# Optimization experiments

Measured on AMD Instinct MI355X. Metric: run time of the kernel, lower is better.

Reference implementation:

```python
import jax, jax.numpy as jnp
from jax import lax

D_MODEL = 1024
BATCH = 4
SEQ = 4096
DEPTH = 2

GRID_W = 64
CTX_LEN = 256
EPS = 1e-6
ROPE_BASE = 10000.0

CONV_CH = 256
CONV_K = 31
RET_HEADS = 4
RET_DK = 64
RET_DV = 64
RET_CHUNK = 64
MLA_HEADS = 8
MLA_Q_RANK = 256
MLA_KV_RANK = 128
MLA_NOPE = 64
MLA_ROPE = 32
MLA_V = 64
D_MIX = CONV_CH + RET_HEADS * RET_DV + MLA_HEADS * MLA_V
PROJ_SIZES = (2 * CONV_CH, RET_HEADS * RET_DK, RET_HEADS * RET_DK, RET_HEADS * RET_DV, RET_HEADS * RET_DV,
              MLA_Q_RANK, MLA_KV_RANK, MLA_ROPE)
D_IN = 2 * CONV_CH + 2 * RET_HEADS * RET_DK + 2 * RET_HEADS * RET_DV + MLA_Q_RANK + MLA_KV_RANK + MLA_ROPE
D_FF = ((8 * D_MODEL // 3 + 255) // 256) * 256
ATTN_BLOCK = 128


def rmsnorm(x, g):
    xf = x.astype(jnp.float32)
    y = xf * lax.rsqrt(jnp.mean(xf * xf, axis=-1, keepdims=True) + EPS)
    return (y * g.astype(jnp.float32)).astype(x.dtype)


def layernorm(x, g, b):
    xf = x.astype(jnp.float32)
    mu = jnp.mean(xf, axis=-1, keepdims=True)
    var = jnp.mean(jnp.square(xf - mu), axis=-1, keepdims=True)
    y = (xf - mu) * lax.rsqrt(var + EPS)
    return (y * g.astype(jnp.float32) + b.astype(jnp.float32)).astype(x.dtype)


def modulate(h, shift, scale):
    return h * (1.0 + scale[:, None, :]) + shift[:, None, :]


def _rotate_half_axis(x, pos):
    f = x.shape[-1] // 2
    inv = ROPE_BASE ** (-jnp.arange(f, dtype=jnp.float32) / f)
    ang = pos.astype(jnp.float32)[:, None] * inv[None, :]
    cos = jnp.cos(ang)[None, :, None, :]
    sin = jnp.sin(ang)[None, :, None, :]
    xf = x.astype(jnp.float32)
    x1, x2 = xf[..., :f], xf[..., f:]
    return jnp.concatenate([x1 * cos - x2 * sin, x1 * sin + x2 * cos], axis=-1).astype(x.dtype)


def rope_2d(x, row, col):
    h = x.shape[-1] // 2
    return jnp.concatenate([_rotate_half_axis(x[..., :h], row), _rotate_half_axis(x[..., h:], col)], axis=-1)


def split_proj(p):
    B, T, _ = p.shape
    parts = []
    off = 0
    for s in PROJ_SIZES:
        parts.append(p[..., off:off + s])
        off += s
    a, q, k, v, g, cq, ckv, kr = parts
    q = q.reshape(B, T, RET_HEADS, RET_DK)
    k = k.reshape(B, T, RET_HEADS, RET_DK) * (RET_DK ** -0.5)
    v = v.reshape(B, T, RET_HEADS, RET_DV)
    return a, q, k, v, g, cq, ckv, kr


def conv_module(a, w_dw, b_dw, ln_g, ln_b):
    u, gt = jnp.split(a, 2, axis=-1)
    y = u * jax.nn.sigmoid(gt)
    y = lax.conv_general_dilated(y, w_dw[:, None, :], window_strides=(1,),
                                 padding=[(CONV_K // 2, CONV_K // 2)],
                                 dimension_numbers=('NWC', 'WIO', 'NWC'),
                                 feature_group_count=CONV_CH) + b_dw
    return jax.nn.silu(layernorm(y, ln_g, ln_b))


def retention_dir(q, k, v, log_g, s0, strict):
    B, T, H, DK = q.shape
    DV = v.shape[-1]
    C = RET_CHUNK
    N = T // C

    def chunks(t):
        return t.astype(jnp.float32).reshape(B, N, C, H, t.shape[-1]).transpose(1, 0, 3, 2, 4)

    qc, kc, vc = chunks(q), chunks(k), chunks(v)
    lg = log_g.astype(jnp.float32)[:, None]
    idx = jnp.arange(C, dtype=jnp.float32)
    diff = idx[:, None] - idx[None, :]
    mask = (diff > 0) if strict else (diff >= 0)
    dmat = jnp.where(mask[None], jnp.exp(lg[:, :, None] * jnp.maximum(diff, 0.0)[None]), 0.0)
    xi = jnp.exp(lg * (idx + 1.0))[:, :, None]
    zeta = jnp.exp(lg * (C - 1.0 - idx))[:, :, None]
    g_chunk = jnp.exp(lg * C)[:, :, None]

    def step(s, inp):
        qi, ki, vi = inp
        inner = jnp.einsum('bhcd,bhmd->bhcm', qi, ki) * dmat
        o = jnp.einsum('bhcm,bhmv->bhcv', inner, vi) + jnp.einsum('bhcd,bhdv->bhcv', qi, s) * xi
        s = s * g_chunk + jnp.einsum('bhmd,bhmv->bhdv', ki * zeta, vi)
        return s, o

    s, o = lax.scan(step, s0, (qc, kc, vc))
    o = o.transpose(1, 0, 3, 2, 4).reshape(B, T, H, DV)
    return o, s


def retention_bidir(q, k, v, log_g, s_fwd, s_bwd):
    o_f, sf = retention_dir(q, k, v, log_g[0], s_fwd, False)
    o_b, sb = retention_dir(q[:, ::-1], k[:, ::-1], v[:, ::-1], log_g[1], s_bwd, True)
    return o_f + o_b[:, ::-1], sf, sb


def retention_final_states(k, v, log_g):
    T = k.shape[1]
    pos = jnp.arange(T, dtype=jnp.float32)
    lg = log_g.astype(jnp.float32)
    wf = jnp.exp(lg[0][None, :] * (T - 1.0 - pos)[:, None])
    wb = jnp.exp(lg[1][None, :] * pos[:, None])
    kf = k.astype(jnp.float32)
    vf = v.astype(jnp.float32)
    sf = jnp.einsum('bthd,th,bthv->bhdv', kf, wf, vf)
    sb = jnp.einsum('bthd,th,bthv->bhdv', kf, wb, vf)
    return sf, sb


def head_groupnorm(o, g):
    B, T, H, DV = o.shape
    mu = jnp.mean(o, axis=-1, keepdims=True)
    var = jnp.mean(jnp.square(o - mu), axis=-1, keepdims=True)
    y = ((o - mu) * lax.rsqrt(var + EPS)).reshape(B, T, H * DV)
    return y * g.astype(jnp.float32)


def mla_q(cq, q_norm_g, w_uq, row, col):
    B, T, _ = cq.shape
    q = (rmsnorm(cq, q_norm_g) @ w_uq).reshape(B, T, MLA_HEADS, MLA_NOPE + MLA_ROPE)
    q_nope, q_rope = q[..., :MLA_NOPE], q[..., MLA_NOPE:]
    if row is not None:
        q_rope = rope_2d(q_rope, row, col)
    return jnp.concatenate([q_nope, q_rope], axis=-1)


def mla_kv(ckv, kr, kv_norm_g, w_ukv, row, col):
    B, T, _ = ckv.shape
    kv = (rmsnorm(ckv, kv_norm_g) @ w_ukv).reshape(B, T, MLA_HEADS, MLA_NOPE + MLA_V)
    k_nope, v = kv[..., :MLA_NOPE], kv[..., MLA_NOPE:]
    kr = kr[:, :, None, :]
    if row is not None:
        kr = rope_2d(kr, row, col)
    k = jnp.concatenate([k_nope, jnp.broadcast_to(kr, (B, T, MLA_HEADS, MLA_ROPE))], axis=-1)
    return k, v


def block_attention(q, k, v):
    B, T, H, dq = q.shape
    dv = v.shape[-1]
    nb = T // ATTN_BLOCK
    scale = dq ** -0.5
    qb = q.reshape(B, nb, ATTN_BLOCK, H, dq).transpose(1, 0, 2, 3, 4)

    def one(qi):
        s = jnp.einsum('bqhd,bkhd->bhqk', qi, k).astype(jnp.float32) * scale
        p = jax.nn.softmax(s, axis=-1).astype(v.dtype)
        return jnp.einsum('bhqk,bkhd->bqhd', p, v)

    o = lax.map(one, qb)
    return o.transpose(1, 0, 2, 3, 4).reshape(B, T, H * dv)


def mixer_out(a, o_ret, g, att, conv_w, conv_b, conv_ln_g, conv_ln_b, ret_gn_g, w_out):
    y_conv = conv_module(a, conv_w, conv_b, conv_ln_g, conv_ln_b)
    y_ret = head_groupnorm(o_ret, ret_gn_g).astype(g.dtype) * jax.nn.silu(g)
    return jnp.concatenate([y_conv, y_ret, att], axis=-1) @ w_out


def swiglu(h, w1, w2):
    u, gt = jnp.split(h @ w1, 2, axis=-1)
    return (jax.nn.silu(gt) * u) @ w2


def setup_inputs(seed: int = 0) -> dict:
    key = jax.random.key(seed)
    ks = iter(jax.random.split(key, 32))
    L = DEPTH

    def nrm(shape, scale):
        return jax.random.normal(next(ks), shape, jnp.float32) * scale

    def gain(n):
        return 1.0 + nrm((L, n), 0.02)

    base = jnp.log1p(-jnp.power(2.0, -5.0 - jnp.arange(RET_HEADS, dtype=jnp.float32)))
    return {
        "x": nrm((BATCH, SEQ, D_MODEL), 1.0),
        "c": nrm((BATCH, D_MODEL), 1.0),
        "ctx": nrm((BATCH, CTX_LEN, D_MODEL), 1.0),
        "c_ctx": nrm((D_MODEL,), 1.0),
        "mod_w": nrm((L, D_MODEL, 6 * D_MODEL), 0.5 * D_MODEL ** -0.5),
        "mod_b": nrm((L, 6 * D_MODEL), 0.02),
        "pre1_g": gain(D_MODEL),
        "post1_g": gain(D_MODEL),
        "pre2_g": gain(D_MODEL),
        "post2_g": gain(D_MODEL),
        "w_in": nrm((L, D_MODEL, D_IN), D_MODEL ** -0.5),
        "conv_w": nrm((L, CONV_K, CONV_CH), CONV_K ** -0.5),
        "conv_b": nrm((L, CONV_CH), 0.02),
        "conv_ln_g": gain(CONV_CH),
        "conv_ln_b": nrm((L, CONV_CH), 0.02),
        "ret_log_decay": base[None, None, :] * jnp.exp(nrm((L, 2, RET_HEADS), 0.1)),
        "ret_gn_g": gain(RET_HEADS * RET_DV),
        "mla_q_norm_g": gain(MLA_Q_RANK),
        "mla_w_uq": nrm((L, MLA_Q_RANK, MLA_HEADS * (MLA_NOPE + MLA_ROPE)), MLA_Q_RANK ** -0.5),
        "mla_kv_norm_g": gain(MLA_KV_RANK),
        "mla_w_ukv": nrm((L, MLA_KV_RANK, MLA_HEADS * (MLA_NOPE + MLA_V)), MLA_KV_RANK ** -0.5),
        "w_out": nrm((L, D_MIX, D_MODEL), D_MIX ** -0.5),
        "ffn_w_in": nrm((L, D_MODEL, 2 * D_FF), D_MODEL ** -0.5),
        "ffn_w_out": nrm((L, D_FF, D_MODEL), D_FF ** -0.5),
    }


def reference(x, c, ctx, c_ctx, mod_w, mod_b, pre1_g, post1_g, pre2_g, post2_g, w_in, conv_w, conv_b,
              conv_ln_g, conv_ln_b, ret_log_decay, ret_gn_g, mla_q_norm_g, mla_w_uq, mla_kv_norm_g, mla_w_ukv,
              w_out, ffn_w_in, ffn_w_out):
    B, T, _ = x.shape
    ROWS = T // GRID_W
    row = jnp.repeat(jnp.arange(ROWS, dtype=jnp.int32), GRID_W)
    col = jnp.tile(jnp.arange(GRID_W, dtype=jnp.int32), ROWS)
    xc = ctx
    for l in range(DEPTH):
        last = l == DEPTH - 1
        sh1, sc1, g1, sh2, sc2, g2 = jnp.split(jax.nn.silu(c) @ mod_w[l] + mod_b[l], 6, axis=-1)
        csh1, csc1, cg1, csh2, csc2, cg2 = jnp.split(jax.nn.silu(c_ctx)[None] @ mod_w[l] + mod_b[l], 6, axis=-1)

        pl = modulate(rmsnorm(x, pre1_g[l]), sh1, sc1) @ w_in[l]
        pc = modulate(rmsnorm(xc, pre1_g[l]), csh1, csc1) @ w_in[l]
        aL, qL, kL, vL, gL, cqL, ckvL, krL = split_proj(pl)
        aC, qC, kC, vC, gC, cqC, ckvC, krC = split_proj(pc)

        lgd = ret_log_decay[l]
        if last:
            sf, sb = retention_final_states(kC, vC, lgd)
        else:
            zeros = jnp.zeros((B, RET_HEADS, RET_DK, RET_DV), jnp.float32)
            oC_ret, sf, sb = retention_bidir(qC, kC, vC, lgd, zeros, zeros)
        oL_ret, _, _ = retention_bidir(rope_2d(qL, row, col), rope_2d(kL, row, col), vL, lgd, sf, sb)

        kmC, vmC = mla_kv(ckvC, krC, mla_kv_norm_g[l], mla_w_ukv[l], None, None)
        kmL, vmL = mla_kv(ckvL, krL, mla_kv_norm_g[l], mla_w_ukv[l], row, col)
        qmL = mla_q(cqL, mla_q_norm_g[l], mla_w_uq[l], row, col)
        attL = block_attention(qmL, jnp.concatenate([kmC, kmL], axis=1), jnp.concatenate([vmC, vmL], axis=1))

        yL = mixer_out(aL, oL_ret, gL, attL, conv_w[l], conv_b[l], conv_ln_g[l], conv_ln_b[l], ret_gn_g[l], w_out[l])
        x = x + g1[:, None, :] * rmsnorm(yL, post1_g[l])
        if not last:
            qmC = mla_q(cqC, mla_q_norm_g[l], mla_w_uq[l], None, None)
            attC = block_attention(qmC, kmC, vmC)
            yC = mixer_out(aC, oC_ret, gC, attC, conv_w[l], conv_b[l], conv_ln_g[l], conv_ln_b[l], ret_gn_g[l], w_out[l])
            xc = xc + cg1[:, None, :] * rmsnorm(yC, post1_g[l])

        hL = swiglu(modulate(rmsnorm(x, pre2_g[l]), sh2, sc2), ffn_w_in[l], ffn_w_out[l])
        x = x + g2[:, None, :] * rmsnorm(hL, post2_g[l])
        if not last:
            hC = swiglu(modulate(rmsnorm(xc, pre2_g[l]), csh2, csc2), ffn_w_in[l], ffn_w_out[l])
            xc = xc + cg2[:, None, :] * rmsnorm(hC, post2_g[l])
    return x
```

## Files before the change

### kernel.hip

```cpp
#include <hip/hip_runtime.h>
#include <hip/hip_cooperative_groups.h>
#include <stdint.h>
#include <cstdio>
namespace cg = cooperative_groups;

typedef unsigned short bf16_t;
typedef __attribute__((ext_vector_type(8))) short bf16x8;
typedef __attribute__((ext_vector_type(16))) float f32x16;
typedef __attribute__((ext_vector_type(4))) unsigned u32x4;

#define DEV __device__ __forceinline__
#define MFMA(a, b, c) __builtin_amdgcn_mfma_f32_32x32x16_bf16((a), (b), (c), 0, 0, 0)

constexpr int DM = 1024;
constexpr int NB = 4;
constexpr int SEQ = 4096;
constexpr int CTXL = 256;
constexpr int NL = NB * SEQ;
constexpr int NC = NB * CTXL;
constexpr int MR = NL + NC;
constexpr int DIN = 1952;
constexpr int PST = 2048;
constexpr int DFF = 2816;
constexpr int SKV = CTXL + SEQ;
constexpr float EPSF = 1e-6f;

constexpr size_t WT_WIN = 0;
constexpr size_t WT_WOUT = WT_WIN + (size_t)2048 * 1024 * 2;
constexpr size_t WT_FIN = WT_WOUT + (size_t)1024 * 1024 * 2;
constexpr size_t WT_FOUT = WT_FIN + (size_t)5632 * 1024 * 2;
constexpr size_t WT_UQ = WT_FOUT + (size_t)1024 * 2816 * 2;
constexpr size_t WT_UKV = WT_UQ + (size_t)1024 * 256 * 2;
constexpr size_t OFF_MODV = WT_UKV + (size_t)1024 * 128 * 2;
constexpr size_t OFF_TAB16 = OFF_MODV + (size_t)2 * 5 * 6144 * 4;
constexpr size_t OFF_TAB8 = OFF_TAB16 + (size_t)64 * 16 * 8;
constexpr size_t OFF_XC = OFF_TAB8 + (size_t)64 * 8 * 8;
constexpr size_t OFF_R1 = OFF_XC + (size_t)NC * DM * 4;
constexpr size_t OFF_P = OFF_R1;
constexpr size_t OFF_KTF = OFF_P + (size_t)MR * PST * 2;
constexpr size_t OFF_KTB = OFF_KTF + (size_t)256 * MR * 2;
constexpr size_t OFF_VRT = OFF_KTB + (size_t)256 * MR * 2;
constexpr size_t OFF_ACT = OFF_R1;
constexpr size_t R1_SIZE = (size_t)MR * DFF * 2;
constexpr size_t OFF_R2 = OFF_R1 + R1_SIZE;
constexpr size_t OFF_ST = OFF_R2;
constexpr size_t OFF_QM = OFF_ST + (size_t)2 * 4 * 4 * 68 * 4096 * 2;
constexpr size_t OFF_QC = OFF_QM + (size_t)NB * 8 * SEQ * 96 * 2;
constexpr size_t OFF_KM = OFF_QC + (size_t)NB * 8 * CTXL * 96 * 2;
constexpr size_t OFF_VT = OFF_KM + (size_t)NB * 8 * SKV * 96 * 2;
constexpr size_t R2_SIZE = (OFF_VT + (size_t)NB * 8 * 64 * SKV * 2) - OFF_R2;
constexpr size_t OFF_Y = OFF_R2;
constexpr size_t OFF_ABUF = OFF_R2 + (size_t)MR * DM * 2;
constexpr size_t OFF_UBUF = OFF_ABUF;
static_assert((size_t)2 * 4 * 4 * 68 * 4096 * 4 <= (size_t)MR * DM * 2, "UBUF");
constexpr size_t OFF_CAT = OFF_R2 + R2_SIZE;
constexpr size_t WS_TOTAL = OFF_CAT + (size_t)MR * DM * 2;
static_assert(OFF_VRT + (size_t)256 * MR * 2 <= OFF_R1 + R1_SIZE, "R1 overflow");
static_assert(OFF_ABUF + (size_t)MR * DM * 2 <= OFF_R2 + R2_SIZE, "R2 overflow");
constexpr size_t OFF_BAR = WS_TOTAL;
constexpr int TILE_CNT_WORDS = 4 * 136 * 64;
constexpr size_t OFF_RSP = OFF_BAR + 163840;
static_assert((size_t)(3456 + TILE_CNT_WORDS) * 4 <= 163840, "counter region");
static_assert(OFF_RSP + (size_t)MR * 12 * 4 <= (size_t)256 * 1024 * 1024, "ws overflow");

struct Params {
  const float *x, *c, *ctx, *c_ctx, *mod_w, *mod_b, *pre1_g, *post1_g, *pre2_g, *post2_g, *w_in, *conv_w, *conv_b,
      *conv_ln_g, *conv_ln_b, *ret_log_decay, *ret_gn_g, *mla_q_norm_g, *mla_w_uq, *mla_kv_norm_g, *mla_w_ukv, *w_out,
      *ffn_w_in, *ffn_w_out;
  float* out;
  unsigned char* ws;
  int ph_lo, ph_hi;
};

typedef __bf16 bf16v2_t __attribute__((ext_vector_type(2)));
typedef float f32v2_t __attribute__((ext_vector_type(2)));
DEV unsigned cvtpk(float lo, float hi) {
  f32v2_t v = {lo, hi};
  bf16v2_t b = __builtin_convertvector(v, bf16v2_t);
  return __builtin_bit_cast(unsigned, b);
}
DEV int otid() {
  int t;
  asm volatile("v_mov_b32 %0, %1" : "=v"(t) : "v"((int)threadIdx.x));
  return t;
}
DEV float bf2f(bf16_t u) { return __uint_as_float(((unsigned)u) << 16); }
DEV float bflo(unsigned u) { return __uint_as_float(u << 16); }
DEV float bfhi(unsigned u) { return __uint_as_float(u & 0xffff0000u); }
DEV float siluf(float x) { return x / (1.f + __expf(-x)); }
DEV float wave_sum(float v) {
  v += __shfl_xor(v, 32);
  v += __shfl_xor(v, 16);
  v += __shfl_xor(v, 8);
  v += __shfl_xor(v, 4);
  v += __shfl_xor(v, 2);
  v += __shfl_xor(v, 1);
  return v;
}
DEV int nloc(int reg, int hh) { return (reg & 3) + 8 * (reg >> 2) + 4 * hh; }
DEV void zero16(f32x16& a) {
#pragma unroll
  for (int i = 0; i < 16; i++) a[i] = 0.f;
}

DEV void gemm_main(const bf16_t* __restrict__ A, int lda, const bf16_t* __restrict__ Bt, int ldb, int nk, int m0,
                   int n0, unsigned char* smem, f32x16 (&acc)[2][2]) {
  const int tid = otid(), lane = tid & 63, w = tid >> 6;
  const int wm = w & 1, wn = w >> 1, r = lane & 31, hh = lane >> 5;
  const int lc = tid & 7, lr = tid >> 3;
  const bf16_t* ga = A + (size_t)(m0 + lr) * lda + lc * 8;
  const bf16_t* gb = Bt + (size_t)(n0 + lr) * ldb + lc * 8;
  const size_t sa32 = (size_t)32 * lda, sb32 = (size_t)32 * ldb;
  uint4 xa0, xa1, xa2, xa3, xb0, xb1, xb2, xb3;
  uint4 ya0, ya1, ya2, ya3, yb0, yb1, yb2, yb3;
#define GLOAD(P, ko)                                  \
  P##a0 = *(const uint4*)(ga + (ko));                 \
  P##a1 = *(const uint4*)(ga + sa32 + (ko));          \
  P##a2 = *(const uint4*)(ga + 2 * sa32 + (ko));      \
  P##a3 = *(const uint4*)(ga + 3 * sa32 + (ko));      \
  P##b0 = *(const uint4*)(gb + (ko));                 \
  P##b1 = *(const uint4*)(gb + sb32 + (ko));          \
  P##b2 = *(const uint4*)(gb + 2 * sb32 + (ko));      \
  P##b3 = *(const uint4*)(gb + 3 * sb32 + (ko));
#define LWRITE(P, buf)                                              \
  *(uint4*)(smem + (buf) * 16384 + wofs) = P##a0;                   \
  *(uint4*)(smem + (buf) * 16384 + wofs + 4096) = P##a1;            \
  *(uint4*)(smem + (buf) * 16384 + wofs + 8192) = P##a2;            \
  *(uint4*)(smem + (buf) * 16384 + wofs + 12288) = P##a3;           \
  *(uint4*)(smem + 32768 + (buf) * 16384 + wofs) = P##b0;           \
  *(uint4*)(smem + 32768 + (buf) * 16384 + wofs + 4096) = P##b1;    \
  *(uint4*)(smem + 32768 + (buf) * 16384 + wofs + 8192) = P##b2;    \
  *(uint4*)(smem + 32768 + (buf) * 16384 + wofs + 12288) = P##b3;
#define FRAG(s, A0, A1, B0, B1)                                   \
  {                                                               \
    const int ch = ((2 * (s) + hh) ^ rsw) << 4;                   \
    A0 = *(const bf16x8*)(cB + aoff + ch);                        \
    A1 = *(const bf16x8*)(cB + aoff + 4096 + ch);                 \
    B0 = *(const bf16x8*)(cA + boff + ch);                        \
    B1 = *(const bf16x8*)(cA + boff + 4096 + ch);                 \
  }
#define MM(A0, A1, B0, B1)                \
  acc[0][0] = MFMA(A0, B0, acc[0][0]);    \
  acc[0][1] = MFMA(A0, B1, acc[0][1]);    \
  acc[1][0] = MFMA(A1, B0, acc[1][0]);    \
  acc[1][1] = MFMA(A1, B1, acc[1][1]);
#define COMPUTE(buf)                                              \
  {                                                               \
    const unsigned char* cA = smem + (buf) * 16384;               \
    const unsigned char* cB = smem + 32768 + (buf) * 16384;       \
    bf16x8 pa0, pa1, pb0, pb1, qa0, qa1, qb0, qb1;                \
    FRAG(0, pa0, pa1, pb0, pb1)                                   \
    FRAG(1, qa0, qa1, qb0, qb1)                                   \
    MM(pa0, pa1, pb0, pb1)                                        \
    FRAG(2, pa0, pa1, pb0, pb1)                                   \
    MM(qa0, qa1, qb0, qb1)                                        \
    FRAG(3, qa0, qa1, qb0, qb1)                                   \
    MM(pa0, pa1, pb0, pb1)                                        \
    MM(qa0, qa1, qb0, qb1)                                        \
    __builtin_amdgcn_sched_group_barrier(0x100, 8, 0);            \
    __builtin_amdgcn_sched_group_barrier(0x008, 4, 0);            \
    __builtin_amdgcn_sched_group_barrier(0x100, 4, 0);            \
    __builtin_amdgcn_sched_group_barrier(0x008, 4, 0);            \
    __builtin_amdgcn_sched_group_barrier(0x100, 4, 0);            \
    __builtin_amdgcn_sched_group_barrier(0x008, 8, 0);            \
  }
  const int wofs = lr * 128 + ((lc ^ ((lr >> 1) & 7)) << 4);
  const int rsw = (r >> 1) & 7;
  const int aoff = (wn * 64 + r) * 128;
  const int boff = (wm * 64 + r) * 128;
  GLOAD(y, 0)
  GLOAD(x, 64)
  LWRITE(y, 0)
#pragma unroll
  for (int ni = 0; ni < 2; ni++)
#pragma unroll
    for (int mi = 0; mi < 2; mi++) zero16(acc[ni][mi]);
  __syncthreads();
  for (int kt = 0; kt < nk; kt += 2) {
    if (kt + 2 < nk) { GLOAD(y, (kt + 2) * 64) }
    __builtin_amdgcn_sched_barrier(0);
    __builtin_amdgcn_s_setprio(1);
    COMPUTE(0)
    __builtin_amdgcn_s_setprio(0);
    __builtin_amdgcn_sched_barrier(0);
    LWRITE(x, 1)
    __syncthreads();
    if (kt + 3 < nk) { GLOAD(x, (kt + 3) * 64) }
    __builtin_amdgcn_sched_barrier(0);
    __builtin_amdgcn_s_setprio(1);
    COMPUTE(1)
    __builtin_amdgcn_s_setprio(0);
    __builtin_amdgcn_sched_barrier(0);
    if (kt + 2 < nk) { LWRITE(y, 0) }
    __syncthreads();
  }
#undef GLOAD
#undef LWRITE
#undef COMPUTE
#undef FRAG
#undef MM
}

DEV void store4(bf16_t* dst, float a, float b, float c, float d) {
  uint2 v;
  v.x = cvtpk(a, b);
  v.y = cvtpk(c, d);
  *(uint2*)dst = v;
}

template <bool WT>
DEV void epi_plain(f32x16 (&acc)[2][2], bf16_t* C, int ldc, int m0, int n0, unsigned char* smem) {
  const int tid = otid(), lane = tid & 63, w = tid >> 6;
  const int wm = w & 1, wn = w >> 1, r = lane & 31, hh = lane >> 5;
#pragma unroll
  for (int ni = 0; ni < 2; ni++)
#pragma unroll
    for (int mi = 0; mi < 2; mi++) {
      unsigned char* dst = smem + (wm * 64 + mi * 32 + r) * 272 + (wn * 64 + ni * 32 + 4 * hh) * 2;
#pragma unroll
      for (int q = 0; q < 4; q++) {
        uint2 v;
        v.x = cvtpk(acc[ni][mi][4 * q], acc[ni][mi][4 * q + 1]);
        v.y = cvtpk(acc[ni][mi][4 * q + 2], acc[ni][mi][4 * q + 3]);
        *(uint2*)(dst + 16 * q) = v;
      }
    }
  __syncthreads();
#pragma unroll
  for (int i = 0; i < 8; i++) {
    const int idx = tid + 256 * i;
    const int row = idx >> 4, ch = idx & 15;
    const u32x4 v = *(const u32x4*)(smem + row * 272 + ch * 16);
    bf16_t* gp = C + (size_t)(m0 + row) * ldc + n0 + ch * 8;
    if (WT) {
      asm volatile("global_store_dwordx4 %0, %1, off sc1\n\ts_nop 1" ::"v"(gp), "v"(v) : "memory");
    } else {
      *(u32x4*)gp = v;
    }
  }
  __syncthreads();
}

DEV void epi_swiglu(f32x16 (&acc)[2][2], bf16_t* Act, int m0, int n0, unsigned char* smem) {
  const int tid = otid(), lane = tid & 63, w = tid >> 6;
  const int wm = w & 1, wn = w >> 1, r = lane & 31, hh = lane >> 5;
#pragma unroll
  for (int mi = 0; mi < 2; mi++) {
    unsigned char* dst = smem + (wm * 64 + mi * 32 + r) * 144 + (wn * 32 + 4 * hh) * 2;
#pragma unroll
    for (int q = 0; q < 4; q++) {
      float o[4];
// ... 298 lines not shown
#pragma unroll
  for (int qt = 0; qt < QT; qt++) {
    zero16(O[0][qt]);
    zero16(O[1][qt]);
    mrow[qt] = -1e30f;
    lrow[qt] = 0.f;
  }
  const int vdv0 = tid >> 3, vc = tid & 7;
  const int kap = (r & 0x13) | ((r & 4) << 1) | ((r & 8) >> 1);
  const int ntiles = nkeys >> 6;
  uint4 rk0, rk1, rk2, rv0, rv1;
  const bf16_t* vg0 = Vb + (size_t)vdv0 * SKV + vc * 8;
  const bf16_t* vg1 = Vb + (size_t)(vdv0 + 32) * SKV + vc * 8;
  {
    const uint4* kg = (const uint4*)(Kb);
    rk0 = kg[tid];
    rk1 = kg[tid + 256];
    rk2 = kg[tid + 512];
    rv0 = *(const uint4*)(vg0);
    rv1 = *(const uint4*)(vg1);
  }
  int kwo0, kwo1, kwo2;
  {
    int ci = tid, key = ci / 12, c = ci - key * 12;
    kwo0 = key * 208 + c * 16;
    ci = tid + 256; key = ci / 12; c = ci - key * 12;
    kwo1 = key * 208 + c * 16;
    ci = tid + 512; key = ci / 12; c = ci - key * 12;
    kwo2 = key * 208 + c * 16;
  }
  const int vwo = vdv0 * 128 + ((vc ^ ((vdv0 >> 1) & 7)) << 4);
  *(uint4*)(smem + kwo0) = rk0;
  *(uint4*)(smem + kwo1) = rk1;
  *(uint4*)(smem + kwo2) = rk2;
  *(uint4*)(smem + 13312 + vwo) = rv0;
  *(uint4*)(smem + 13312 + vwo + 4096) = rv1;
#pragma unroll
  for (int qt = 0; qt < QT; qt++)
#pragma unroll
    for (int s = 0; s < 6; s++) asm volatile("" ::"v"(qf[qt][s]));
  __syncthreads();
  const int rsw = (r >> 1) & 7;
  for (int kt = 0; kt < ntiles; kt++) {
    const int cur = kt & 1;
    if (kt + 1 < ntiles) {
      const uint4* kg = (const uint4*)(Kb + (size_t)(kt + 1) * 64 * 96);
      rk0 = kg[tid];
      rk1 = kg[tid + 256];
      rk2 = kg[tid + 512];
      rv0 = *(const uint4*)(vg0 + (kt + 1) * 64);
      rv1 = *(const uint4*)(vg1 + (kt + 1) * 64);
    }
    __builtin_amdgcn_sched_barrier(0);
    const unsigned char* Kl = smem + cur * 21504;
    const unsigned char* Vl = Kl + 13312;
    f32x16 S[2][QT];
#pragma unroll
    for (int qt = 0; qt < QT; qt++) {
      zero16(S[0][qt]);
      zero16(S[1][qt]);
    }
#pragma unroll
    for (int s = 0; s < 6; s++) {
      const bf16x8 k0 = *(const bf16x8*)(Kl + kap * 208 + (2 * s + hh) * 16);
      const bf16x8 k1 = *(const bf16x8*)(Kl + (32 + kap) * 208 + (2 * s + hh) * 16);
#pragma unroll
      for (int qt = 0; qt < QT; qt++) {
        S[0][qt] = MFMA(k0, qf[qt][s], S[0][qt]);
        S[1][qt] = MFMA(k1, qf[qt][s], S[1][qt]);
      }
    }
    bf16x8 pf[QT][4];
#pragma unroll
    for (int qt = 0; qt < QT; qt++) {
      float mx = S[0][qt][0];
#pragma unroll
      for (int i = 1; i < 16; i++) mx = fmaxf(mx, S[0][qt][i]);
#pragma unroll
      for (int i = 0; i < 16; i++) mx = fmaxf(mx, S[1][qt][i]);
      mx = fmaxf(mx, __shfl_xor(mx, 32));
      if (__any(mx > mrow[qt] + 8.f)) {
        const float mnew = fmaxf(mrow[qt], mx);
        const float alpha = __builtin_amdgcn_exp2f(mrow[qt] - mnew);
        mrow[qt] = mnew;
        lrow[qt] *= alpha;
#pragma unroll
        for (int i = 0; i < 16; i++) {
          O[0][qt][i] *= alpha;
          O[1][qt][i] *= alpha;
        }
      }
      const float mcur = mrow[qt];
      float sum = 0.f;
#pragma unroll
      for (int mt = 0; mt < 2; mt++)
#pragma unroll
        for (int i = 0; i < 16; i++) {
          const float pv = __builtin_amdgcn_exp2f(S[mt][qt][i] - mcur);
          S[mt][qt][i] = pv;
          sum += pv;
        }
      lrow[qt] += sum;
#pragma unroll
      for (int ks = 0; ks < 4; ks++) {
        const int mt = ks >> 1, o = 8 * (ks & 1);
        u32x4 u;
        u.x = cvtpk(S[mt][qt][o + 0], S[mt][qt][o + 1]);
        u.y = cvtpk(S[mt][qt][o + 2], S[mt][qt][o + 3]);
        u.z = cvtpk(S[mt][qt][o + 4], S[mt][qt][o + 5]);
        u.w = cvtpk(S[mt][qt][o + 6], S[mt][qt][o + 7]);
        pf[qt][ks] = __builtin_bit_cast(bf16x8, u);
      }
    }
#pragma unroll
    for (int ks = 0; ks < 4; ks++) {
      const int ch = ((2 * ks + hh) ^ rsw) << 4;
      const bf16x8 v0 = *(const bf16x8*)(Vl + r * 128 + ch);
      const bf16x8 v1 = *(const bf16x8*)(Vl + (32 + r) * 128 + ch);
#pragma unroll
      for (int qt = 0; qt < QT; qt++) {
        O[0][qt] = MFMA(v0, pf[qt][ks], O[0][qt]);
        O[1][qt] = MFMA(v1, pf[qt][ks], O[1][qt]);
      }
    }
    if (kt + 1 < ntiles) {
      unsigned char* nb = smem + (cur ^ 1) * 21504;
      *(uint4*)(nb + kwo0) = rk0;
      *(uint4*)(nb + kwo1) = rk1;
      *(uint4*)(nb + kwo2) = rk2;
      *(uint4*)(nb + 13312 + vwo) = rv0;
      *(uint4*)(nb + 13312 + vwo + 4096) = rv1;
    }
    __syncthreads();
  }
#pragma unroll
  for (int qt = 0; qt < QT; qt++) {
    const float lt = lrow[qt] + __shfl_xor(lrow[qt], 32);
    const float inv = 1.f / lt;
    const int qi = qw0 + qt * 32 + r;
    const int m = isctx ? (NL + b * CTXL + qi) : (b * SEQ + qi);
#pragma unroll
    for (int dvt = 0; dvt < 2; dvt++) {
      bf16_t* dst = CAT + (size_t)m * DM + 512 + hq * 64 + dvt * 32 + 4 * hh;
#pragma unroll
      for (int q = 0; q < 4; q++)
        store4(dst + 8 * q, O[dvt][qt][4 * q] * inv, O[dvt][qt][4 * q + 1] * inv, O[dvt][qt][4 * q + 2] * inv,
               O[dvt][qt][4 * q + 3] * inv);
    }
  }
}

DEV int chunk_rowbase(int b, int cidx) { return cidx < 4 ? NL + b * CTXL + cidx * 64 : b * SEQ + (cidx - 4) * 64; }

DEV void ret_local_task(const Params& p, int b, int cidx, int h) {
  const int lane = otid() & 63, w = otid() >> 6;
  const int r = lane & 31, hh = lane >> 5;
  const int dvh = w & 1, dkh = w >> 1;
  const int rowbase = chunk_rowbase(b, cidx);
  const bf16_t* VRT = (const bf16_t*)(p.ws + OFF_VRT);
  const bf16_t* KTF = (const bf16_t*)(p.ws + OFF_KTF);
  const bf16_t* KTB = (const bf16_t*)(p.ws + OFF_KTB);
  float* UB = (float*)(p.ws + OFF_UBUF);
  const bf16_t* arow = VRT + (size_t)(h * 64 + dvh * 32 + r) * MR + rowbase + 8 * hh;
  const size_t boff = (size_t)(h * 64 + dkh * 32 + r) * MR + rowbase + 8 * hh;
  bf16x8 va[4], kf[4], kb[4];
#pragma unroll
  for (int s = 0; s < 4; s++) {
    va[s] = *(const bf16x8*)(arow + 16 * s);
    kf[s] = *(const bf16x8*)(KTF + boff + 16 * s);
    kb[s] = *(const bf16x8*)(KTB + boff + 16 * s);
  }
  __builtin_amdgcn_sched_barrier(0);
  f32x16 uf, ub;
  zero16(uf);
  zero16(ub);
#pragma unroll
  for (int s = 0; s < 4; s++) {
    uf = MFMA(va[s], kf[s], uf);
    ub = MFMA(va[s], kb[s], ub);
  }
#pragma unroll
  for (int dir = 0; dir < 2; dir++) {
    float* Up = UB + ((((size_t)dir * 4 + b) * 4 + h) * 68 + cidx) * 4096 + (dvh * 32) * 64 + dkh * 32 + r;
#pragma unroll
    for (int rg = 0; rg < 16; rg++) Up[nloc(rg, hh) * 64] = dir == 0 ? uf[rg] : ub[rg];
  }
}

DEV void ret_scan_elem(const Params& p, int l) {
  const int gid = blockIdx.x * 256 + otid();
  const float* __restrict__ UB = (const float*)(p.ws + OFF_UBUF);
  bf16_t* __restrict__ ST = (bf16_t*)(p.ws + OFF_ST);
  for (int idx = gid; idx < 32 * 4096; idx += gridDim.x * 256) {
    const int e = idx & 4095, dbh = idx >> 12;
    const int dir = dbh >> 4, h = dbh & 3;
    const float g64 = __expf(p.ret_log_decay[l * 8 + dir * 4 + h] * 64.f);
    const float* Up = UB + (size_t)dbh * 68 * 4096 + e;
    bf16_t* Sp = ST + (size_t)dbh * 68 * 4096 + e;
    float u[68];
#pragma unroll
    for (int c = 0; c < 68; c++) u[c] = Up[(size_t)c * 4096];
    float sv[68];
    float S = 0.f;
    if (dir == 0) {
#pragma unroll
      for (int c = 0; c < 68; c++) {
        sv[c] = S;
        S = S * g64 + u[c];
      }
    } else {
#pragma unroll
      for (int c = 3; c >= 0; c--) {
        sv[c] = S;
        S = S * g64 + u[c];
      }
#pragma unroll
      for (int c = 67; c >= 4; c--) {
        sv[c] = S;
        S = S * g64 + u[c];
      }
    }
#pragma unroll
    for (int c = 0; c < 68; c++) Sp[(size_t)c * 4096] = (bf16_t)(cvtpk(sv[c], sv[c]) & 0xffff);
  }
}

DEV void ret_out_task(const Params& p, int l, int b, int cidx, int hp) {
  const int lane = otid() & 63, w = otid() >> 6;
  const int r = lane & 31, hh = lane >> 5;
  const int h = hp * 2 + (w >> 1), jh = w & 1;
  const int rowbase = chunk_rowbase(b, cidx);
  const bf16_t* P = (const bf16_t*)(p.ws + OFF_P);
  const bf16_t* VRT = (const bf16_t*)(p.ws + OFF_VRT);
  const bf16_t* ST = (const bf16_t*)(p.ws + OFF_ST);
  bf16_t* CAT = (bf16_t*)(p.ws + OFF_CAT);
  const int kap = (r & 0x13) | ((r & 4) << 1) | ((r & 8) >> 1);
  const int j = jh * 32 + r;
  const size_t mrow = (size_t)(rowbase + j);
  bf16x8 qf[4];
#pragma unroll
  for (int s = 0; s < 4; s++) qf[s] = *(const bf16x8*)(P + mrow * PST + 512 + h * 64 + 16 * s + 8 * hh);
  bf16x8 kfr[2][4];
#pragma unroll
  for (int mt = 0; mt < 2; mt++)
#pragma unroll
    for (int s = 0; s < 4; s++)
      kfr[mt][s] = *(const bf16x8*)(P + (size_t)(rowbase + mt * 32 + kap) * PST + 768 + h * 64 + 16 * s + 8 * hh);
  bf16x8 vfr[4][2];
#pragma unroll
  for (int ks = 0; ks < 4; ks++)
#pragma unroll
    for (int dvt = 0; dvt < 2; dvt++)
      vfr[ks][dvt] = *(const bf16x8*)(VRT + (size_t)(h * 64 + dvt * 32 + r) * MR + rowbase + 16 * ks + 8 * hh);
  __builtin_amdgcn_sched_barrier(0);
  f32x16 X[2];
  zero16(X[0]);
  zero16(X[1]);
#pragma unroll
  for (int mt = 0; mt < 2; mt++)
#pragma unroll
    for (int s = 0; s < 4; s++) X[mt] = MFMA(kfr[mt][s], qf[s], X[mt]);
  bf16x8 sfr[2][4][2];
#pragma unroll
  for (int dir = 0; dir < 2; dir++) {
    const bf16_t* Sp = ST + ((((size_t)dir * 4 + b) * 4 + h) * 68 + cidx) * 4096;
#pragma unroll
    for (int s = 0; s < 4; s++)
#pragma unroll
      for (int dvt = 0; dvt < 2; dvt++) sfr[dir][s][dvt] = *(const bf16x8*)(Sp + (dvt * 32 + r) * 64 + 16 * s + 8 * hh);
  }
  __builtin_amdgcn_sched_barrier(0);
  const float lf = p.ret_log_decay[l * 8 + h], lb = p.ret_log_decay[l * 8 + 4 + h];
#pragma unroll
  for (int mt = 0; mt < 2; mt++)
#pragma unroll
    for (int rg = 0; rg < 16; rg++) {
      const int mkey = mt * 32 + (rg & 3) + 4 * ((rg >> 2) & 1) + 8 * hh + 16 * (rg >> 3);
      const int d = j - mkey;
      const float wgt = d >= 0 ? __expf(lf * (float)d) : __expf(lb * (float)(-d));
      X[mt][rg] *= wgt;
    }
  bf16x8 xw[4];
#pragma unroll
  for (int ks = 0; ks < 4; ks++) {
    const int mt = ks >> 1, o = 8 * (ks & 1);
    u32x4 u;
    u.x = cvtpk(X[mt][o + 0], X[mt][o + 1]);
    u.y = cvtpk(X[mt][o + 2], X[mt][o + 3]);
    u.z = cvtpk(X[mt][o + 4], X[mt][o + 5]);
    u.w = cvtpk(X[mt][o + 6], X[mt][o + 7]);
    xw[ks] = __builtin_bit_cast(bf16x8, u);
  }
  f32x16 O[2];
  zero16(O[0]);
  zero16(O[1]);
#pragma unroll
  for (int ks = 0; ks < 4; ks++)
#pragma unroll
    for (int dvt = 0; dvt < 2; dvt++) {
      O[dvt] = MFMA(vfr[ks][dvt], xw[ks], O[dvt]);
    }
#pragma unroll
  for (int dir = 0; dir < 2; dir++) {
    f32x16 T[2];
    zero16(T[0]);
    zero16(T[1]);
#pragma unroll
    for (int s = 0; s < 4; s++)
#pragma unroll
      for (int dvt = 0; dvt < 2; dvt++) T[dvt] = MFMA(sfr[dir][s][dvt], qf[s], T[dvt]);
    const float xi = dir == 0 ? __expf(lf * (float)(j + 1)) : __expf(lb * (float)(64 - j));
#pragma unroll
    for (int i = 0; i < 16; i++) {
      O[0][i] += xi * T[0][i];
      O[1][i] += xi * T[1][i];
    }
  }
  float s1 = 0.f;
#pragma unroll
  for (int i = 0; i < 16; i++) s1 += O[0][i] + O[1][i];
  s1 += __shfl_xor(s1, 32);
  const float mu = s1 * (1.f / 64.f);
  float s2 = 0.f;
#pragma unroll
  for (int i = 0; i < 16; i++) {
    const float a = O[0][i] - mu, c = O[1][i] - mu;
    s2 += a * a + c * c;
  }
  s2 += __shfl_xor(s2, 32);
  const float rstd = rsqrtf(s2 * (1.f / 64.f) + EPSF);
  const float* gn = p.ret_gn_g + l * 256;
#pragma unroll
  for (int dvt = 0; dvt < 2; dvt++)
#pragma unroll
    for (int q = 0; q < 4; q++) {
      const int col = h * 64 + dvt * 32 + 8 * q + 4 * hh;
      const float4 gg = *(const float4*)(gn + col);
      const uint2 gt = *(const uint2*)(P + mrow * PST + 1280 + col);
      const float o0 = (O[dvt][4 * q + 0] - mu) * rstd * gg.x * siluf(bflo(gt.x));
      const float o1 = (O[dvt][4 * q + 1] - mu) * rstd * gg.y * siluf(bfhi(gt.x));
      const float o2 = (O[dvt][4 * q + 2] - mu) * rstd * gg.z * siluf(bflo(gt.y));
      const float o3 = (O[dvt][4 * q + 3] - mu) * rstd * gg.w * siluf(bfhi(gt.y));
      store4(CAT + mrow * DM + 256 + col, o0, o1, o2, o3);
    }
}

template <int TP>
DEV void conv_acc(float (&acc)[32], const float (&wj)[31], float gv) {
#pragma unroll
  for (int t = 0; t < 32; t++) {
    const int j = TP - t;
// ... 297 lines not shown
    for (int i = 0; i < 32; i++) {
      const int kk = kg * 256 + kb + i;
      a0 += sv[kk] * wv[i];
      a1 += sv[1024 + kk] * wv[i];
      a2 += sv[2048 + kk] * wv[i];
      a3 += sv[3072 + kk] * wv[i];
      a4 += sv[4096 + kk] * wv[i];
    }
  }
  float* red = sv + 5120;
  red[(kg * 5 + 0) * 64 + col] = a0;
  red[(kg * 5 + 1) * 64 + col] = a1;
  red[(kg * 5 + 2) * 64 + col] = a2;
  red[(kg * 5 + 3) * 64 + col] = a3;
  red[(kg * 5 + 4) * 64 + col] = a4;
  __syncthreads();
  float* modv = (float*)(p.ws + OFF_MODV);
  for (int i = tid; i < 320; i += 256) {
    const int mb = i >> 6, cc = i & 63;
    float s = 0.f;
#pragma unroll
    for (int g = 0; g < 4; g++) s += red[(g * 5 + mb) * 64 + cc];
    modv[(size_t)(l * 5 + mb) * 6144 + col0 + cc] = s + p.mod_b[l * 6144 + col0 + cc];
  }
  __syncthreads();
}

DEV void tab_task(const Params& p) {
  float2* tab16 = (float2*)(p.ws + OFF_TAB16);
  float2* tab8 = (float2*)(p.ws + OFF_TAB8);
  for (int i = otid(); i < 1024 + 512; i += 256) {
    if (i < 1024) {
      const int pos = i >> 4, f = i & 15;
      const float inv = __builtin_amdgcn_exp2f(-(float)f * (13.287712379549449f / 16.f));
      const float ang = (float)pos * inv;
      tab16[i] = make_float2(__cosf(ang), __sinf(ang));
    } else {
      const int ii = i - 1024;
      const int pos = ii >> 3, f = ii & 7;
      const float inv = __builtin_amdgcn_exp2f(-(float)f * (13.287712379549449f / 8.f));
      const float ang = (float)pos * inv;
      tab8[ii] = make_float2(__cosf(ang), __sinf(ang));
    }
  }
}


#define XB_TMO      128
#define XB_XCNT(j)  (256  + 64 * (j))
#define XB_XSUB(j)  (1280 + 64 * (j))
#define XB_XGEN(j)  (2304 + 64 * (j))
#define XB_TOP      3328
#define XB_TOPGEN   3392
#define XCD_BAR_WORDS 3456
#define XB_SPIN_CAP (1u << 20)
DEV unsigned xb_ld(unsigned* p) { return __hip_atomic_load(p, __ATOMIC_RELAXED, __HIP_MEMORY_SCOPE_AGENT); }
DEV unsigned xb_add(unsigned* p, unsigned v) { return __hip_atomic_fetch_add(p, v, __ATOMIC_RELAXED, __HIP_MEMORY_SCOPE_AGENT); }
DEV unsigned xb_xcc_id() { return (unsigned)__builtin_amdgcn_s_getreg((3 << 11) | 20) & 0xFu; }
#define XB_SPIN(cond, bar) do { unsigned _sp = 0; while (cond) { __builtin_amdgcn_s_sleep(1); \
    if ((++_sp & 255u) == 0u) { if (xb_ld(&(bar)[XB_TMO])) break; if (_sp > XB_SPIN_CAP) { atomicAdd(&(bar)[XB_TMO], 1u); break; } } } } while (0)
struct XcdBarrier { unsigned* bar; unsigned x; unsigned nloc, nx; };
DEV void xcd_barrier_complete(unsigned* bar, unsigned x, unsigned& nloc, unsigned& nx) {
  const unsigned G = gridDim.x * gridDim.y * gridDim.z;
  unsigned sum, cnt, mine, sp = 0u;
  for (;;) {
    sum = 0u; cnt = 0u; mine = 0u;
#pragma unroll
    for (unsigned j = 0; j < 16; ++j) { const unsigned c = xb_ld(&bar[XB_XCNT(j)]); sum += c; cnt += (c > 0u) ? 1u : 0u; mine = (j == x) ? c : mine; }
    if (sum == G) break;
    __builtin_amdgcn_s_sleep(1);
    if ((++sp & 255u) == 0u) { if (xb_ld(&bar[XB_TMO])) break; if (sp > XB_SPIN_CAP) { atomicAdd(&bar[XB_TMO], 1u); break; } }
  }
  nloc = mine > 0u ? mine : 1u; nx = cnt > 0u ? cnt : 1u;
}
DEV void xcd_barrier(XcdBarrier& b) {
  asm volatile("s_waitcnt vmcnt(0)" ::: "memory");
  __syncthreads();
  if (otid() == 0) {
    unsigned* bar = b.bar;
    __builtin_amdgcn_s_waitcnt(0);
    if (b.nloc == 0u) xcd_barrier_complete(bar, b.x, b.nloc, b.nx);
    const unsigned nloc = b.nloc, nx = b.nx;
    const unsigned old = xb_add(&bar[XB_XSUB(b.x)], 1u);
    const unsigned gen = old / nloc;
    if (old + 1u == (gen + 1u) * nloc) {
      __builtin_amdgcn_fence(__ATOMIC_RELEASE, "agent");
      asm volatile("s_waitcnt vmcnt(0)" ::: "memory");
      const unsigned og = xb_add(&bar[XB_TOP], 1u);
      const unsigned tg = og / nx;
      if (og + 1u == (tg + 1u) * nx) xb_add(&bar[XB_TOPGEN], 1u);
      else XB_SPIN(xb_ld(&bar[XB_TOPGEN]) == tg, bar);
      __builtin_amdgcn_fence(__ATOMIC_ACQUIRE, "agent");
      xb_add(&bar[XB_XGEN(b.x)], 1u);
      asm volatile("s_waitcnt vmcnt(0)" ::: "memory");
    } else {
      XB_SPIN(xb_ld(&bar[XB_XGEN(b.x)]) == gen, bar);
      __builtin_amdgcn_fence(__ATOMIC_ACQUIRE, "agent");
      asm volatile("s_waitcnt vmcnt(0)" ::: "memory");
    }
  }
  b.nloc = __builtin_amdgcn_readfirstlane(b.nloc);
  b.nx = __builtin_amdgcn_readfirstlane(b.nx);
  __syncthreads();
}

DEV void tile_publish(unsigned* cnt) {
  asm volatile("s_waitcnt vmcnt(0)" ::: "memory");
  __syncthreads();
  if (otid() == 0) (void)xb_add(cnt, 1u);
}
DEV void tile_wait(unsigned* cnt) {
  if (otid() == 0) {
    unsigned sp = 0u;
    while (xb_ld(cnt) < 8u) {
      __builtin_amdgcn_s_sleep(1);
      if (++sp > (1u << 22)) break;
    }
    __builtin_amdgcn_fence(__ATOMIC_ACQUIRE, "agent");
    asm volatile("s_waitcnt vmcnt(0)" ::: "memory");
  }
  __syncthreads();
}

constexpr int ATT_QT = 1;
constexpr int ATT_QB = 128 * ATT_QT;

DEV void run_phase(const Params& pin, int ph, unsigned char* smem) {
  Params p = pin;
  {
    size_t zoff;
    asm volatile("s_mov_b64 %0, 0" : "=s"(zoff));
    p.ws = pin.ws + zoff;
  }
  const int bid = blockIdx.x, nb = gridDim.x;
  float* modv = (float*)(p.ws + OFF_MODV);
  float* XC = (float*)(p.ws + OFF_XC);
  bf16_t* ABUF = (bf16_t*)(p.ws + OFF_ABUF);
  bf16_t* YB = (bf16_t*)(p.ws + OFF_Y);
  if (ph == 0) {
    const int total = WSET_N0 + 192 + 1;
    for (int t = bid; t < total; t += nb) {
      if (t < 192) mod_task(p, t, smem);
      else if (t == 192) tab_task(p);
      else wconv_set(p, 0, t - 193, smem);
    }
    return;
  }
  if (ph == 1) {
    row_phase(p, bid * 4, MR >> 1, nb * 4, p.x, p.ctx, nullptr, nullptr, nullptr, 0, nullptr, nullptr, p.pre1_g, modv, 0, 1, ABUF);
    return;
  }
  const int l = (ph - 2) / 10;
  int k = (ph - 2) % 10;
  if (k == 2) { ret_scan_elem(p, l); return; }
  if (k > 2) k -= 1;
  const bool last = (l == 1);
  const bool fused = (nb & 63) == 0;
  const int MT_ALL = MR / 128, MT_ACT = last ? NL / 128 : MR / 128;
  switch (k) {
    case 0: {
      const int total = MT_ALL * 16;
      for (int t = bid; t < total; t += nb) {
        const int mt = t % MT_ALL, nt = t / MT_ALL;
        f32x16 acc[2][2];
        gemm_main(ABUF, DM, (const bf16_t*)(p.ws + WT_WIN), DM, 16, mt * 128, nt * 128, smem, acc);
        epi_win(p, l, acc, mt * 128, nt * 128, smem);
      }
      wconv_tail(p, last ? 4 : 1, last ? WSET_N4 : WSET_N1, total, smem);
    } break;
    case 1: {
      const int nconv = (last ? NL : MR) / 32;
      const int nloc_t = 4 * 68 * 4;
      const int total = nloc_t + nconv;
      for (int t = bid; t < total; t += nb) {
        if (t < nloc_t) ret_local_task(p, (t >> 2) & 3, t >> 4, t & 3);
        else conv_task(p, l, t - nloc_t, smem);
      }
    } break;
    case 2: {
      const int nq = MT_ACT * 8, nkv = MT_ALL * 8;
      const int nret = (last ? 64 : 68) * 4 * 2;
      const int total = nq + nkv + nret;
      for (int t = bid; t < total; t += nb) {
        if (t < nq) mla_q_tile(p, t % MT_ACT, t / MT_ACT, smem);
        else if (t < nq + nkv) { const int u = t - nq; mla_kv_tile(p, u % MT_ALL, u / MT_ALL, smem); }
        else {
          const int u = t - nq - nkv;
          const int hp = u & 1, bb = (u >> 1) & 3, cc = u >> 3;
          ret_out_task(p, l, bb, last ? cc + 4 : cc, hp);
        }
      }
    } break;
    case 3: {
      const int nlat = 32 * (SEQ / ATT_QB);
      const int nctx = last ? 0 : 32 * (CTXL / ATT_QB);
      const int total = nlat + nctx;
      for (int t = bid; t < total; t += nb) {
        if (t < nlat) {
          const int bh = t % 32, qb = t / 32;
          attn_task<ATT_QT>(p, bh >> 3, bh & 7, qb * ATT_QB, false, SKV, smem);
        } else {
          const int u = t - nlat;
          const int bh = u % 32, qb = u / 32;
          attn_task<ATT_QT>(p, bh >> 3, bh & 7, qb * ATT_QB, true, CTXL, smem);
        }
      }
    } break;
    case 4: {
      const int total = MT_ACT * 8;
      if (fused) {
        const int G = nb >> 3, xx = bid & 7, jj = bid >> 3, nn = jj & 7, slot = jj >> 3;
        unsigned* cnt = (unsigned*)(p.ws + OFF_BAR) + XCD_BAR_WORDS + (l * 2 + 0) * 136 * 64;
        const float* ml = modv + (size_t)l * 5 * 6144;
        for (int mt = slot * 8 + xx; mt < MT_ACT; mt += G) {
          f32x16 acc[2][2];
          gemm_main((const bf16_t*)(p.ws + OFF_CAT), DM, (const bf16_t*)(p.ws + WT_WOUT), DM, 16, mt * 128, nn * 128, smem, acc);
          epi_plain<true>(acc, YB, DM, mt * 128, nn * 128, smem);
          tile_publish(cnt + mt * 64);
        }
        for (int mt = slot * 8 + xx; mt < MT_ACT; mt += G) {
          tile_wait(cnt + mt * 64);
          const int prb = (mt * 128 + nn * 16) >> 1;
          row_phase(p, prb, prb + 8, 4, l == 0 ? p.x : p.out, l == 0 ? p.ctx : XC, YB, p.post1_g + l * DM, ml, 2, p.out, XC,
                    p.pre2_g + l * DM, ml, 3, 4, ABUF);
        }
        if (!last) wconv_tail(p, 2, WSET_N2, total, smem);
        break;
      }
      for (int t = bid; t < total; t += nb) {
        const int mt = t % MT_ACT, nt = t / MT_ACT;
        f32x16 acc[2][2];
        gemm_main((const bf16_t*)(p.ws + OFF_CAT), DM, (const bf16_t*)(p.ws + WT_WOUT), DM, 16, mt * 128, nt * 128, smem, acc);
        epi_plain<false>(acc, YB, DM, mt * 128, nt * 128, smem);
      }
      if (!last) wconv_tail(p, 2, WSET_N2, total, smem);
    } break;
    case 5: {
      const float* ml = modv + (size_t)l * 5 * 6144;
      row_phase(p, bid * 4, (last ? NL : MR) >> 1, nb * 4, l == 0 ? p.x : p.out, l == 0 ? p.ctx : XC, YB, p.post1_g + l * DM, ml, 2,
                p.out, XC, p.pre2_g + l * DM, ml, 3, 4, ABUF);
    } break;
    case 6: {
      const int total = MT_ACT * 44;
      for (int t = bid; t < total; t += nb) {
        const int mt = t % MT_ACT, nt = t / MT_ACT;
        f32x16 acc[2][2];
        gemm_main(ABUF, DM, (const bf16_t*)(p.ws + WT_FIN), DM, 16, mt * 128, nt * 128, smem, acc);
        epi_swiglu(acc, (bf16_t*)(p.ws + OFF_ACT), mt * 128, nt * 128, smem);
      }
    } break;
    case 7: {
      const int total = MT_ACT * 8;
      if (fused) {
        const int G = nb >> 3, xx = bid & 7, jj = bid >> 3, nn = jj & 7, slot = jj >> 3;
        unsigned* cnt = (unsigned*)(p.ws + OFF_BAR) + XCD_BAR_WORDS + (l * 2 + 1) * 136 * 64;
        const float* ml = modv + (size_t)l * 5 * 6144;
        const float* mn = modv + (size_t)(last ? l : l + 1) * 5 * 6144;
        for (int mt = slot * 8 + xx; mt < MT_ACT; mt += G) {
          f32x16 acc[2][2];
          gemm_main((const bf16_t*)(p.ws + OFF_ACT), DFF, (const bf16_t*)(p.ws + WT_FOUT), DFF, 44, mt * 128, nn * 128, smem, acc);
          epi_plain<true>(acc, YB, DM, mt * 128, nn * 128, smem);
          tile_publish(cnt + mt * 64);
        }
        for (int mt = slot * 8 + xx; mt < MT_ACT; mt += G) {
          tile_wait(cnt + mt * 64);
          const int prb = (mt * 128 + nn * 16) >> 1;
          if (!last) row_phase(p, prb, prb + 8, 4, p.out, XC, YB, p.post2_g + l * DM, ml, 5, p.out, XC, p.pre1_g + (l + 1) * DM, mn, 0, 1, ABUF);
          else row_phase(p, prb, prb + 8, 4, p.out, XC, YB, p.post2_g + l * DM, ml, 5, p.out, XC, nullptr, nullptr, 0, 0, nullptr);
        }
        if (!last) wconv_tail(p, 3, WSET_N3, total, smem);
        break;
      }
      for (int t = bid; t < total; t += nb) {
        const int mt = t % MT_ACT, nt = t / MT_ACT;
        f32x16 acc[2][2];
        gemm_main((const bf16_t*)(p.ws + OFF_ACT), DFF, (const bf16_t*)(p.ws + WT_FOUT), DFF, 44, mt * 128, nt * 128, smem, acc);
        epi_plain<false>(acc, YB, DM, mt * 128, nt * 128, smem);
      }
      if (!last) wconv_tail(p, 3, WSET_N3, total, smem);
    } break;
    case 8: {
      const float* ml = modv + (size_t)l * 5 * 6144;
      if (!last) {
        const float* mn = modv + (size_t)(l + 1) * 5 * 6144;
        row_phase(p, bid * 4, MR >> 1, nb * 4, p.out, XC, YB, p.post2_g + l * DM, ml, 5, p.out, XC, p.pre1_g + (l + 1) * DM, mn, 0, 1, ABUF);
      } else {
        row_phase(p, bid * 4, NL >> 1, nb * 4, p.out, XC, YB, p.post2_g + l * DM, ml, 5, p.out, XC, nullptr, nullptr, 0, 0, nullptr);
      }
    } break;
  }
}

__global__ void __launch_bounds__(256, 2) mega_kernel(Params p) {
  __shared__ __attribute__((aligned(16))) unsigned char smem[65536];
  XcdBarrier xb;
  xb.bar = (unsigned*)(p.ws + OFF_BAR);
  xb.x = xb_xcc_id();
  xb.nloc = 0u;
  xb.nx = 0u;
  if (threadIdx.x == 0) (void)xb_add(&xb.bar[XB_XCNT(xb.x)], 1u);
  const bool fused = (gridDim.x & 63) == 0;
  for (int ph = p.ph_lo; ph < p.ph_hi; ph++) {
    if (fused && ph >= 2) {
      const int kr = (ph - 2) % 10;
      if (kr == 6 || kr == 9) continue;
    }
    run_phase(p, ph, smem);
    if (ph + 1 < p.ph_hi && !(fused && ph == 20)) xcd_barrier(xb);
  }
}

extern "C" void kernel_launch(void* const* d_in, const int* in_sizes, int n_in, void* d_out, int out_size, void* d_ws,
                              size_t ws_size, hipStream_t stream) {
  static int grid_blocks = 0;
  if (!grid_blocks) {
    int dev = 0, cus = 0, per_cu = 0;
    hipGetDevice(&dev);
    hipDeviceGetAttribute(&cus, hipDeviceAttributeMultiprocessorCount, dev);
    hipOccupancyMaxActiveBlocksPerMultiprocessor(&per_cu, mega_kernel, 256, 0);
    if (per_cu > 2) per_cu = 2;
    if (per_cu < 1) per_cu = 1;
    grid_blocks = cus * per_cu;
  }
  Params p{};
  const float** pp = (const float**)&p;
  for (int i = 0; i < 24; i++) pp[i] = (const float*)d_in[i];
  p.out = (float*)d_out;
  p.ws = (unsigned char*)d_ws;
#ifndef SPLIT_LAUNCH
#define SPLIT_LAUNCH 0
#endif
#if SPLIT_LAUNCH
  for (int ph = 0; ph < 22; ph++) {
    p.ph_lo = ph;
    p.ph_hi = ph + 1;
    void* args[] = {&p};
    hipError_t e = hipLaunchCooperativeKernel((void*)mega_kernel, dim3(grid_blocks), dim3(256), args, 0, stream);
    if (e != hipSuccess) fprintf(stderr, "cooperative launch failed: %s (grid %d)\n", hipGetErrorString(e), grid_blocks);
  }
#else
  p.ph_lo = 0;
  p.ph_hi = 22;
  hipMemsetAsync((unsigned char*)d_ws + OFF_BAR, 0, (XCD_BAR_WORDS + TILE_CNT_WORDS) * 4, stream);
  void* args[] = {&p};
  hipError_t e = hipLaunchCooperativeKernel((void*)mega_kernel, dim3(grid_blocks), dim3(256), args, 0, stream);
  if (e != hipSuccess) fprintf(stderr, "cooperative launch failed: %s (grid %d)\n", hipGetErrorString(e), grid_blocks);
#endif
}
```

Baseline: 1.986 ms.

## Fuse retention scan into local-chunk phase using per-head completion counters

Removes the separate grid-wide barrier phase for the retention chunk scan by having local-chunk tasks publish their partial states with atomic stores and bump a per-(batch, head) counter. Scan workers in the same phase spin on that counter until all 68 chunks are present, then run the scan. This drops one global barrier per layer and overlaps the scan with the remaining conv tasks, at the cost of spin-waiting, extra atomics, and a possible stall if scan waiters occupy blocks before producers are scheduled.

```diff
diff --git a/kernel.hip b/kernel.hip
--- a/kernel.hip
+++ b/kernel.hip
@@ -58,7 +58,8 @@
 static_assert(OFF_VRT + (size_t)256 * MR * 2 <= OFF_R1 + R1_SIZE, "R1 overflow");
 static_assert(OFF_ABUF + (size_t)MR * DM * 2 <= OFF_R2 + R2_SIZE, "R2 overflow");
 constexpr size_t OFF_BAR = WS_TOTAL;
-constexpr int TILE_CNT_WORDS = 4 * 136 * 64;
+constexpr int SCAN_CNT_BASE = 4 * 136 * 64;
+constexpr int TILE_CNT_WORDS = 4 * 136 * 64 + 2 * 16 * 64;
 constexpr size_t OFF_RSP = OFF_BAR + 163840;
 static_assert((size_t)(3456 + TILE_CNT_WORDS) * 4 <= 163840, "counter region");
 static_assert(OFF_RSP + (size_t)MR * 12 * 4 <= (size_t)256 * 1024 * 1024, "ws overflow");
@@ -97,6 +98,8 @@
   v += __shfl_xor(v, 1);
   return v;
 }
+DEV unsigned xb_ld(unsigned* p);
+DEV unsigned xb_add(unsigned* p, unsigned v);
 DEV int nloc(int reg, int hh) { return (reg & 3) + 8 * (reg >> 2) + 4 * hh; }
 DEV void zero16(f32x16& a) {
 #pragma unroll
@@ -701,7 +704,7 @@
 
 DEV int chunk_rowbase(int b, int cidx) { return cidx < 4 ? NL + b * CTXL + cidx * 64 : b * SEQ + (cidx - 4) * 64; }
 
-DEV void ret_local_task(const Params& p, int b, int cidx, int h) {
+DEV void ret_local_task(const Params& p, int b, int cidx, int h, unsigned* cnt) {
   const int lane = otid() & 63, w = otid() >> 6;
   const int r = lane & 31, hh = lane >> 5;
   const int dvh = w & 1, dkh = w >> 1;
@@ -732,11 +735,15 @@
   for (int dir = 0; dir < 2; dir++) {
     float* Up = UB + ((((size_t)dir * 4 + b) * 4 + h) * 68 + cidx) * 4096 + (dvh * 32) * 64 + dkh * 32 + r;
 #pragma unroll
-    for (int rg = 0; rg < 16; rg++) Up[nloc(rg, hh) * 64] = dir == 0 ? uf[rg] : ub[rg];
-  }
-}
-
-DEV void ret_scan_elem(const Params& p, int l) {
+    for (int rg = 0; rg < 16; rg++)
+      __hip_atomic_store(Up + nloc(rg, hh) * 64, dir == 0 ? uf[rg] : ub[rg], __ATOMIC_RELAXED, __HIP_MEMORY_SCOPE_AGENT);
+  }
+  asm volatile("s_waitcnt vmcnt(0)" ::: "memory");
+  __syncthreads();
+  if (otid() == 0) (void)xb_add(cnt, 1u);
+}
+
+DEV void ret_scan_elem(const Params& p, int l, unsigned* cntbase) {
   const int gid = blockIdx.x * 256 + otid();
   const float* __restrict__ UB = (const float*)(p.ws + OFF_UBUF);
   bf16_t* __restrict__ ST = (bf16_t*)(p.ws + OFF_ST);
@@ -746,6 +753,19 @@
     const float g64 = __expf(p.ret_log_decay[l * 8 + dir * 4 + h] * 64.f);
     const float* Up = UB + (size_t)dbh * 68 * 4096 + e;
     bf16_t* Sp = ST + (size_t)dbh * 68 * 4096 + e;
+    if (cntbase) {
+      unsigned* c_ = cntbase + (dbh & 15) * 64;
+      if (otid() == 0) {
+        unsigned sp = 0u;
+        while (xb_ld(c_) < 68u) {
+          __builtin_amdgcn_s_sleep(1);
+          if (++sp > (1u << 22)) break;
+        }
+        __builtin_amdgcn_fence(__ATOMIC_ACQUIRE, "agent");
+        asm volatile("s_waitcnt vmcnt(0)" ::: "memory");
+      }
+      __syncthreads();
+    }
     float u[68];
 #pragma unroll
     for (int c = 0; c < 68; c++) u[c] = Up[(size_t)c * 4096];
@@ -1349,7 +1369,7 @@
   }
   const int l = (ph - 2) / 10;
   int k = (ph - 2) % 10;
-  if (k == 2) { ret_scan_elem(p, l); return; }
+  if (k == 2) { ret_scan_elem(p, l, nullptr); return; }
   if (k > 2) k -= 1;
   const bool last = (l == 1);
   const bool fused = (nb & 63) == 0;
@@ -1368,11 +1388,13 @@
     case 1: {
       const int nconv = (last ? NL : MR) / 32;
       const int nloc_t = 4 * 68 * 4;
+      unsigned* scnt = (unsigned*)(p.ws + OFF_BAR) + XCD_BAR_WORDS + SCAN_CNT_BASE + l * 16 * 64;
       const int total = nloc_t + nconv;
       for (int t = bid; t < total; t += nb) {
-        if (t < nloc_t) ret_local_task(p, (t >> 2) & 3, t >> 4, t & 3);
+        if (t < nloc_t) ret_local_task(p, (t >> 2) & 3, t >> 4, t & 3, scnt + (((t >> 2) & 3) * 4 + (t & 3)) * 64);
         else conv_task(p, l, t - nloc_t, smem);
       }
+      if (fused) ret_scan_elem(p, l, scnt);
     } break;
     case 2: {
       const int nq = MT_ACT * 8, nkv = MT_ALL * 8;
@@ -1500,7 +1522,7 @@
   for (int ph = p.ph_lo; ph < p.ph_hi; ph++) {
     if (fused && ph >= 2) {
       const int kr = (ph - 2) % 10;
-      if (kr == 6 || kr == 9) continue;
+      if (kr == 2 || kr == 6 || kr == 9) continue;
     }
     run_phase(p, ph, smem);
     if (ph + 1 < p.ph_hi && !(fused && ph == 20)) xcd_barrier(xb);
```

Result: faster. 1.945 ms (-2.0%).
